# Optimization experiments

Measured on AMD Instinct MI355X. Metric: run time of the kernel, lower is better.

The kernel has to match this reference:

```python
"""One layer of a chunk-causal hybrid encoder trunk with parallel head groups (Hymba-style).

Inputs:  x (BATCH, SEQ, D_MODEL) float32 plus per-layer parameters stacked on a leading DEPTH axis.
Output:  (BATCH, SEQ, D_MODEL) float32.

Per layer:
  h = RMSNorm(x)
  p = h @ W_in   (one combined projection; columns partitioned among head groups)
    group A (forgetting attention, 8 heads x 64): q, k, v, per-head forget-gate logits
    group B (multi-head latent attention, 8 heads): q latent, kv latent, shared rotary key
  o = concat(group A heads, group B heads) @ W_o ;  x = x + o
  x = x + W2 relu(W1 RMSNorm(x))^2
Final RMSNorm.
"""
import math
import jax, jax.numpy as jnp
from jax import lax
import numpy as np

D_MODEL = 1024
BATCH = 1
SEQ = 16384
DEPTH = 1

CHUNK = 64
Q_BLOCK = 128
EPS = 1e-6
FOX_HEADS = 8
FOX_HD = 64
FOX_W = FOX_HEADS * FOX_HD
MLA_HEADS = 8
MLA_NOPE = 64
MLA_ROPE = 32
MLA_V = 64
Q_LORA = 256
KV_LORA = 128
ROPE_THETA = 10000.0
MLA_W = MLA_HEADS * MLA_V
MIX_W = FOX_W + MLA_W
IN_SIZES = (FOX_W, FOX_W, FOX_W, FOX_HEADS, Q_LORA, KV_LORA, MLA_ROPE)
IN_COLS = int(sum(IN_SIZES))
IN_SPLITS = [int(s) for s in np.cumsum(IN_SIZES)[:-1]]
D_FF = 4 * D_MODEL


def _rmsnorm(x, g):
    xf = x.astype(jnp.float32)
    y = xf * lax.rsqrt(jnp.mean(xf * xf, axis=-1, keepdims=True) + EPS)
    return (y * g.astype(jnp.float32)).astype(x.dtype)


def _rope(x, pos):
    half = x.shape[-1] // 2
    inv = ROPE_THETA ** (-jnp.arange(half, dtype=jnp.float32) / half)
    ang = pos.astype(jnp.float32)[:, None] * inv[None, :]
    cos = jnp.cos(ang).astype(x.dtype)
    sin = jnp.sin(ang).astype(x.dtype)
    x1, x2 = x[..., :half], x[..., half:]
    return jnp.concatenate([x1 * cos - x2 * sin, x2 * cos + x1 * sin], axis=-1)


def _block_sweep(q, k, v, block_bias, scale):
    """Softmax attention swept over 128-query blocks.
    q, k: (B, H, S, dk); v: (B, H, S, dv); block_bias(i) -> additive float32 bias
    broadcastable to (B, H, Q_BLOCK, S) with -inf at masked positions."""
    b, h, s, dk = q.shape
    nb = s // Q_BLOCK
    qb = q.reshape(b, h, nb, Q_BLOCK, dk).transpose(2, 0, 1, 3, 4)

    def one(args):
        i, qi = args
        logits = jnp.einsum('bhqd,bhkd->bhqk', qi, k).astype(jnp.float32) * scale
        probs = jax.nn.softmax(logits + block_bias(i), axis=-1)
        return jnp.einsum('bhqk,bhkd->bhqd', probs.astype(v.dtype), v)

    out = lax.map(one, (jnp.arange(nb), qb))
    return out.transpose(1, 2, 0, 3, 4).reshape(b, h, s, v.shape[-1])


def _hybrid_mixer(h, pos, w_in, b_f, g_q, w_q_up, g_kv, w_kv_up, w_o):
    b, s, _ = h.shape
    p = jnp.einsum('bsd,dc->bsc', h, w_in)
    fq, fk, fv, f_logit, q_lat, kv_lat, k_rope_raw = jnp.split(p, IN_SPLITS, axis=-1)
    kpos = jnp.arange(s)

    def heads(t, nh):
        return t.reshape(b, s, nh, -1).transpose(0, 2, 1, 3)
    fq, fk, fv = heads(fq, FOX_HEADS), heads(fk, FOX_HEADS), heads(fv, FOX_HEADS)
    log_f = jax.nn.log_sigmoid((f_logit + b_f).astype(jnp.float32))
    logcum = jnp.cumsum(log_f, axis=1).transpose(0, 2, 1)

    def fox_bias(i):
        start = i * Q_BLOCK
        cq = lax.dynamic_slice_in_dim(logcum, start, Q_BLOCK, axis=2)
        qpos = start + jnp.arange(Q_BLOCK)
        mask = kpos[None, :] <= qpos[:, None]
        return jnp.where(mask, cq[..., None] - logcum[:, :, None, :], -jnp.inf)

    o_fox = _block_sweep(fq, fk, fv, fox_bias, 1.0 / math.sqrt(FOX_HD))

    cq = jnp.einsum('bsr,rc->bsc', _rmsnorm(q_lat, g_q), w_q_up)
    cq = heads(cq, MLA_HEADS)
    q_mla = jnp.concatenate([cq[..., :MLA_NOPE], _rope(cq[..., MLA_NOPE:], pos)], axis=-1)
    ckv = jnp.einsum('bsr,rc->bsc', _rmsnorm(kv_lat, g_kv), w_kv_up)
    ckv = heads(ckv, MLA_HEADS)
    k_nope, v_mla = ckv[..., :MLA_NOPE], ckv[..., MLA_NOPE:]
    k_rope = _rope(k_rope_raw, pos)[:, None]
    k_mla = jnp.concatenate(
        [k_nope, jnp.broadcast_to(k_rope, (b, MLA_HEADS, s, MLA_ROPE))], axis=-1)

    def chunk_bias(i):
        qpos = i * Q_BLOCK + jnp.arange(Q_BLOCK)
        mask = (kpos // CHUNK)[None, :] <= (qpos // CHUNK)[:, None]
        return jnp.where(mask, jnp.float32(0.0), jnp.float32(-jnp.inf))[None, None]

    o_mla = _block_sweep(q_mla, k_mla, v_mla, chunk_bias,
                         1.0 / math.sqrt(MLA_NOPE + MLA_ROPE))

    o = jnp.concatenate([o_fox, o_mla], axis=1)
    o = o.transpose(0, 2, 1, 3).reshape(b, s, MIX_W)
    return jnp.einsum('bsc,cd->bsd', o, w_o)


def setup_inputs(seed: int = 0) -> dict:
    key = jax.random.key(seed)
    ks = jax.random.split(key, 16)
    L = DEPTH

    def w(k, shape, fan_in):
        return jax.random.normal(k, shape, jnp.float32) * fan_in ** -0.5

    def gain(k, shape):
        return 1.0 + 0.05 * jax.random.normal(k, shape, jnp.float32)

    return {
        "x": jax.random.normal(ks[0], (BATCH, SEQ, D_MODEL), jnp.float32),
        "g_mix": gain(ks[1], (L, D_MODEL)),
        "w_in": w(ks[2], (L, D_MODEL, IN_COLS), D_MODEL),
        "b_f": 3.0 + 0.5 * jax.random.normal(ks[3], (L, FOX_HEADS), jnp.float32),
        "g_q": gain(ks[4], (L, Q_LORA)),
        "w_q_up": w(ks[5], (L, Q_LORA, MLA_HEADS * (MLA_NOPE + MLA_ROPE)), Q_LORA),
        "g_kv": gain(ks[6], (L, KV_LORA)),
        "w_kv_up": w(ks[7], (L, KV_LORA, MLA_HEADS * (MLA_NOPE + MLA_V)), KV_LORA),
        "w_o": w(ks[8], (L, MIX_W, D_MODEL), MIX_W),
        "g_mlp": gain(ks[9], (L, D_MODEL)),
        "w_ff1": w(ks[10], (L, D_MODEL, D_FF), D_MODEL),
        "w_ff2": w(ks[11], (L, D_FF, D_MODEL), D_FF),
        "g_final": gain(ks[12], (D_MODEL,)),
    }


def reference(x, g_mix, w_in, b_f, g_q, w_q_up, g_kv, w_kv_up, w_o,
              g_mlp, w_ff1, w_ff2, g_final):
    pos = jnp.arange(x.shape[1])
    for l in range(DEPTH):
        h = _rmsnorm(x, g_mix[l])
        x = x + _hybrid_mixer(h, pos, w_in[l], b_f[l], g_q[l], w_q_up[l],
                              g_kv[l], w_kv_up[l], w_o[l])
        h2 = _rmsnorm(x, g_mlp[l])
        u = jnp.einsum('bsd,df->bsf', h2, w_ff1[l])
        x = x + jnp.einsum('bsf,fd->bsd', jnp.square(jax.nn.relu(u)), w_ff2[l])
    return _rmsnorm(x, g_final)
```

## Files before the change

### kernel.hip

```cpp
#include <hip/hip_runtime.h>
#include <hip/hip_cooperative_groups.h>
#include <hip/hip_bf16.h>
#include <cstdio>
#include <cstdint>
#include <cmath>
namespace pg8 {
#define PG8_LAS __attribute__((address_space(3)))
typedef unsigned short bf16_t;
typedef short bf16x8 __attribute__((ext_vector_type(8)));
typedef float f32x4 __attribute__((ext_vector_type(4)));
typedef unsigned u32x4 __attribute__((ext_vector_type(4)));
constexpr int BM = 256, BK = 64, HALF = 128, HTB = HALF * BK * 2  , STAGE_BYTES = 8 * HTB, NXCD = 8, WGM = 8;

__host__ __device__ __forceinline__ int lds_byte(int r, int c) { const int st = (r >> 4) * 2 + (c >> 5), rr = r & 15, cc = c & 31, ob = rr * 64 + cc * 2; return st * 1024 + (ob ^ (((ob >> 9) & 1) << 5)); }
__host__ __device__ __forceinline__ void stage_rc(int b, int& R, int& C) { const int st = b / 1024, sb = b % 1024, swz = sb ^ (((sb >> 9) & 1) << 5); R = (st >> 1) * 16 + swz / 64; C = (st & 1) * 32 + (swz % 64) / 2; }
__host__ __device__ __forceinline__ int perm32(int rho) { const int n = rho >> 4, i = rho & 15; return 8 * (i >> 2) + 4 * n + (i & 3); }

struct Unit { int pm, pn; };
struct Gemm { const bf16_t* A; const bf16_t* Bt; int M, N, K; int lda; };

struct StaticOrder {
    int nM, nN, nwg, G, c;
    __host__ __device__ void init(int M, int N, int G_, int c_) { nM = M / BM; nN = N / BM; nwg = nM * nN; G = G_; c = c_; }
    __host__ __device__ bool next(int i, Unit& u) const {
// ... 87 lines not shown
    }
};
struct EpiIn {
    static constexpr bool PERM = true, AFTER_DRAIN = false;
    bf16_t* O; int ldc; float scale0; float* ssq; float* sskv; const float* rt; const float* bf; float* lf; int nrows;
    __device__ __forceinline__ void operator()(const f32x4 (&acc)[2][2][4][2], const Unit& u, int wr, int wc, int fr, int fq) const {
        const int row0 = u.pm * BM + wr * 64 + fr, col0 = u.pn * BM + wc * 32 + 8 * fq; const int pn = u.pn;
        const float sc = pn < 2 ? scale0 : 1.f;
#pragma unroll
        for (int ai = 0; ai < 2; ++ai)
#pragma unroll
            for (int m = 0; m < 4; ++m) { const int row = row0 + ai * HALF + m * 16; bf16_t* rowp = O + (size_t)row * ldc + col0; float s0 = 0.f, s1 = 0.f;
#pragma unroll
                for (int bj = 0; bj < 2; ++bj) { f32x4 v0 = acc[ai][bj][m][0] * sc, v1 = acc[ai][bj][m][1] * sc;
                    const float sq = ((v0[0] * v0[0] + v0[1] * v0[1]) + (v0[2] * v0[2] + v0[3] * v0[3])) + ((v1[0] * v1[0] + v1[1] * v1[1]) + (v1[2] * v1[2] + v1[3] * v1[3]));
                    if (bj == 0) s0 = sq; else s1 = sq;
                    bool store = true;
                    if (pn == 7 && bj == 1) { store = (wc == 0);
                        if (wc == 0) { const f32x4* t = (const f32x4*)(rt + (size_t)row * 32 + 8 * fq); const f32x4 t0 = t[0], t1 = t[1]; f32x4 w0, w1;
                            w0[0] = v0[0] * t0[0] - v0[1] * t0[1]; w0[1] = v0[1] * t0[0] + v0[0] * t0[1];
                            w0[2] = v0[2] * t0[2] - v0[3] * t0[3]; w0[3] = v0[3] * t0[2] + v0[2] * t0[3];
                            w1[0] = v1[0] * t1[0] - v1[1] * t1[1]; w1[1] = v1[1] * t1[0] + v1[0] * t1[1];
                            w1[2] = v1[2] * t1[2] - v1[3] * t1[3]; w1[3] = v1[3] * t1[2] + v1[2] * t1[3];
                            v0 = w0; v1 = w1; }
                        else if (wc == 1 && fq == 0) {
#pragma unroll
                            for (int e = 0; e < 8; ++e) { const float z = (e < 4 ? v0[e & 3] : v1[e & 3]) + bf[e]; lf[(size_t)e * nrows + row] = fminf(z, 0.f) - log1pf(expf(-fabsf(z))); } } }
                    if (store) { u32x4 w; w.x = cvt_pk_bf16(v0[0], v0[1]); w.y = cvt_pk_bf16(v0[2], v0[3]); w.z = cvt_pk_bf16(v1[0], v1[1]); w.w = cvt_pk_bf16(v1[2], v1[3]);
                        *(u32x4*)(rowp + bj * HALF) = w; } }
                if (pn == 6) { float s = s0 + s1; s += __shfl_xor(s, 16); s += __shfl_xor(s, 32); if (fq == 0) ssq[(size_t)row * 4 + wc] = s; }
                if (pn == 7) { float s = s0; s += __shfl_xor(s, 16); s += __shfl_xor(s, 32); if (fq == 0) sskv[(size_t)row * 4 + wc] = s; }
                asm volatile("" ::: "memory"); }
    }
};
struct EpiRes {
    static constexpr bool PERM = false, AFTER_DRAIN = false;
    const float* base; float* out; int ldc; bf16_t* ob; float* ss;
    __device__ __forceinline__ void operator()(const f32x4 (&acc)[2][2][4][2], const Unit& u, int wr, int wc, int fr, int fq) const {
        typedef unsigned u32x2v __attribute__((ext_vector_type(2)));
        const int row0 = u.pm * BM + wr * 64 + fr, col0 = u.pn * BM + wc * 32 + 4 * fq;
#pragma unroll
        for (int ai = 0; ai < 2; ++ai)
#pragma unroll
            for (int m = 0; m < 4; ++m) { const int row = row0 + ai * HALF + m * 16; const size_t off = (size_t)row * ldc + col0; float s = 0.f;
#pragma unroll
                for (int bj = 0; bj < 2; ++bj)
#pragma unroll
                    for (int n = 0; n < 2; ++n) { const f32x4 v = *(const f32x4*)(base + off + bj * HALF + n * 16) + acc[ai][bj][m][n];
                        *(f32x4*)(out + off + bj * HALF + n * 16) = v; s += (v[0] * v[0] + v[1] * v[1]) + (v[2] * v[2] + v[3] * v[3]);
                        if (ob) { u32x2v w; w.x = cvt_pk_bf16(v[0], v[1]); w.y = cvt_pk_bf16(v[2], v[3]); *(u32x2v*)(ob + off + bj * HALF + n * 16) = w; } }
                if (ss) { s += __shfl_xor(s, 16); s += __shfl_xor(s, 32); if (fq == 0) ss[(size_t)row * 16 + u.pn * 4 + wc] = s; }
                asm volatile("" ::: "memory");
            }
    }
};
struct EpiSqRelu {
    static constexpr bool PERM = true, AFTER_DRAIN = false;
    bf16_t* O; int ldc; const float* ss; float eps; float inv_n;
    __device__ __forceinline__ void operator()(const f32x4 (&acc)[2][2][4][2], const Unit& u, int wr, int wc, int fr, int fq) const {
        const int row0 = u.pm * BM + wr * 64 + fr, col0 = u.pn * BM + wc * 32 + 8 * fq;
#pragma unroll
        for (int ai = 0; ai < 2; ++ai)
#pragma unroll
            for (int m = 0; m < 4; ++m) { const int row = row0 + ai * HALF + m * 16;
                const f32x4* sp = (const f32x4*)(ss + (size_t)row * 16); const f32x4 a = sp[0], b = sp[1], c = sp[2], d = sp[3];
                const float tot = ((a[0] + a[1]) + (a[2] + a[3])) + ((b[0] + b[1]) + (b[2] + b[3])) + ((c[0] + c[1]) + (c[2] + c[3])) + ((d[0] + d[1]) + (d[2] + d[3]));
                const float rstd = 1.0f / sqrtf(tot * inv_n + eps);
#pragma unroll
                for (int bj = 0; bj < 2; ++bj) { f32x4 v0 = acc[ai][bj][m][0] * rstd, v1 = acc[ai][bj][m][1] * rstd;
#pragma unroll
                    for (int e = 0; e < 4; ++e) { const float x0 = fmaxf(v0[e], 0.f), x1 = fmaxf(v1[e], 0.f); v0[e] = x0 * x0; v1[e] = x1 * x1; }
                    u32x4 w; w.x = cvt_pk_bf16(v0[0], v0[1]); w.y = cvt_pk_bf16(v0[2], v0[3]); w.z = cvt_pk_bf16(v1[0], v1[1]); w.w = cvt_pk_bf16(v1[2], v1[3]);
                    *(u32x4*)(O + (size_t)row * ldc + col0 + bj * HALF) = w; }
                asm volatile("" ::: "memory"); }
    }
};


template <class Epi, class Sched, bool ALIGN_EPI = false, bool SP2 = false>
__device__ __forceinline__ void gemm_phase(PG8_LAS unsigned char* lds, const Gemm g, const Sched& S, const Epi& E) {
    const int tid = threadIdx.x, wid = __builtin_amdgcn_readfirstlane(tid >> 6), lane = tid & 63, wr = wid >> 2, wc = wid & 3, fr = lane & 15, fq = lane >> 4;
    const int K = g.K, nt = K / BK, lda = g.lda ? g.lda : g.K;
    unsigned voffA[2], voffB[2];
#pragma unroll
    for (int i = 0; i < 2; ++i) { int R, C; stage_rc(tid * 16 + i * 8192, R, C); const int Rb = Epi::PERM ? ((R & ~31) + perm32(R & 31)) : R;
        voffA[i] = (unsigned)(R * lda + C) * 2u; voffB[i] = (unsigned)(Rb * K + C) * 2u; }
    const size_t kstep = (size_t)(BK * 2);
    const size_t hstep = (size_t)HALF * K * 2;
    const size_t tstep = 2 * hstep;
    const size_t hstepA = (size_t)HALF * lda * 2, tstepA = 2 * hstepA;
    const unsigned ldsw = (unsigned)wid * 1024u;
    const int aoff = lds_byte(wr * 64 + fr, fq * 8), boff = lds_byte(wc * 32 + fr, fq * 8);
#define PG8_SA(b, h) (((b) * 2 + (h)) * HTB)
#define PG8_SB(b, h) ((4 + (b) * 2 + (h)) * HTB)
#define PG8_STAGE(bufoff, gbase, voff) do { _Pragma("unroll") for (int _i = 0; _i < 2; ++_i) \
        __builtin_amdgcn_global_load_lds((const unsigned*)((const char*)(gbase) + (voff)[_i]), (PG8_LAS unsigned*)(lds + (bufoff) + ldsw + _i * 8192), 16, 0, 0); } while (0)
#define PG8_LDA(dst, b, h) do { _Pragma("unroll") for (int m = 0; m < 4; ++m) _Pragma("unroll") for (int k = 0; k < 2; ++k) dst[m][k] = *(const PG8_LAS bf16x8*)(lds + PG8_SA(b, h) + aoff + m * 2048 + k * 1024); } while (0)
#define PG8_LDB(dst, b, h) do { _Pragma("unroll") for (int n = 0; n < 2; ++n) _Pragma("unroll") for (int k = 0; k < 2; ++k) dst[n][k] = *(const PG8_LAS bf16x8*)(lds + PG8_SB(b, h) + boff + n * 2048 + k * 1024); } while (0)
#define PG8_MMA(ai, bj, At, Bt) do { __builtin_amdgcn_s_setprio(1); _Pragma("unroll") for (int m = 0; m < 4; ++m) _Pragma("unroll") for (int n = 0; n < 2; ++n) _Pragma("unroll") for (int k = 0; k < 2; ++k) \
        acc[ai][bj][m][n] = __builtin_amdgcn_mfma_f32_16x16x32_bf16(Bt[n][k], At[m][k], acc[ai][bj][m][n], 0, 0, 0); __builtin_amdgcn_s_setprio(0); } while (0)
#define PG8_WAIT_V(n) asm volatile("s_waitcnt vmcnt(" #n ")" ::: "memory")
#define PG8_WAIT_L(n) asm volatile("s_waitcnt lgkmcnt(" #n ")" ::: "memory")
#define PG8_BAR __builtin_amdgcn_s_barrier()
#define PG8_SCHED __builtin_amdgcn_sched_barrier(0)
    Unit cur, nxt; int ui = 0;
    if (!S.next(0, cur)) return;
// ... 192 lines not shown
    const short one = hi ? (short)0 : (short)0x3F80;
    if (!MLA) qr[NQR - 1] = (bf16x8){one, one, one, 0, 0, 0, 0, 0};
    int t0 = 0;
    if (!MLA) {
        float nq = 0.f;
#pragma unroll
        for (int d0 = 0; d0 < 4; ++d0)
#pragma unroll
            for (int e = 0; e < 8; ++e) { const float v = __uint_as_float((unsigned)(unsigned short)qr[d0][e] << 16); nq += v * v; }
        nq += __shfl_xor(nq, 32);
#pragma unroll
        for (int o_ = 16; o_ >= 1; o_ >>= 1) nq = fmaxf(nq, __shfl_xor(nq, o_));
        if (lane == 0) wsf[0] = nq;
        asm volatile("s_waitcnt lgkmcnt(0)\n\ts_barrier" ::: "memory");
        float qm = 0.f;
#pragma unroll
        for (int w = 0; w < NW; ++w) qm = fmaxf(qm, ((const LAS3 float*)(shm + LDS_WS))[w * 64]);
        const float thr = bias_h[q0] - 170.f - 2.f * sqrtf(qm * kmax2);
        int best = 0;
        for (int tt = 1 + lane; tt <= NT - 4; tt += 64) { if (bias_h[64 * tt - 1] < thr) best = tt; }
#pragma unroll
        for (int o_ = 32; o_ >= 1; o_ >>= 1) best = max(best, __shfl_xor(best, o_));
        t0 = __builtin_amdgcn_readfirstlane(best);
        asm volatile("s_waitcnt lgkmcnt(0)\n\ts_barrier" ::: "memory");
    }
    ATT_DMA_K(t0); ATT_DMA_V(t0, (t0 & 3) * VSLOT); ATT_DMA_K(t0 + 1); ATT_DMA_K(t0 + 2);
    float mhat = 0.f, l_reg = 0.f; f32x16 o[2]; o[0] = f32x16{}; o[1] = f32x16{}; f32x16 negm = f32x16{};
    const int qrel = wid * QBLK + r32;
    const lds_cptr kp0 = (lds_cptr)shm + LDS_K + hi * 1024 + r32 * 16;
    const lds_cptr vp0 = (lds_cptr)shm + LDS_V + ((lane >> 4) & 1) * 32 + (lane & 3) * 8 + (4 * hi + ((lane & 15) >> 2)) * 64;
    f32x16 C0, C1; u32x4 pw[4]; bool resc = false;
#define ATT_TOP(t) do { if ((t) == t0 || (t) + 2 >= NT) { ATT_WAIT_BAR(0); } else if (xw) { ATT_WAIT_BAR(3); } else { ATT_WAIT_BAR(2); } \
        if ((t) + 3 < NT) ATT_DMA_K((t) + 3); if ((t) + 1 < NT) ATT_DMA_V((t) + 1, (((t) + 1) & 3) * VSLOT); } while (0)
#define ATT_MASK(C0, C1, t) do { const int kbq_ = 64 * ((t) - (NT - 4)) + 4 * hi; \
        _Pragma("unroll") for (int r = 0; r < 16; ++r) { const int kv_ = kbq_ + (r & 3) + 8 * (r >> 2); if (kv_ > qrel) C0[r] = -INFINITY; if (kv_ + 32 > qrel) C1[r] = -INFINITY; } } while (0)
#define ATT_DECIDE(C0, C1, FIRST) do { \
        float a_ = fmaxf(fmaxf(C0[0], C0[1]), C1[0]), b_ = fmaxf(fmaxf(C0[2], C0[3]), C1[1]); a_ = fmaxf(fmaxf(a_, C1[2]), C1[3]); \
        _Pragma("unroll") for (int r = 4; r < 16; r += 4) { a_ = fmaxf(fmaxf(a_, C0[r]), C0[r + 1]); b_ = fmaxf(fmaxf(b_, C0[r + 2]), C0[r + 3]); a_ = fmaxf(fmaxf(a_, C1[r]), C1[r + 1]); b_ = fmaxf(fmaxf(b_, C1[r + 2]), C1[r + 3]); } \
        float rm_ = fmaxf(a_, b_); { auto rr_ = __builtin_amdgcn_permlane32_swap(__float_as_uint(rm_), __float_as_uint(rm_), false, false); rm_ = fmaxf(__uint_as_float(rr_[0]), __uint_as_float(rr_[1])); } \
        resc = false; \
        if ((FIRST) || __any(rm_ > THRL)) { float dl_ = (FIRST) ? rm_ : fmaxf(rm_, 0.f); \
            if (!MLA) { const float nm_ = -(mhat + dl_); const unsigned h_ = cvtpk_s(nm_, 0.f) & 0xffffu; const float r1_ = nm_ - __uint_as_float(h_ << 16); const unsigned m_ = cvtpk_s(r1_, 0.f) & 0xffffu; \
                const float r2_ = r1_ - __uint_as_float(m_ << 16); const unsigned l_ = cvtpk_s(r2_, 0.f) & 0xffffu; \
                const float mn_ = -((__uint_as_float(h_ << 16) + __uint_as_float(m_ << 16)) + __uint_as_float(l_ << 16)); dl_ = mn_ - mhat; mhat = mn_; \
                if (hi == 0) qr[NQR - 1] = (bf16x8){one, one, one, (short)h_, (short)m_, (short)l_, 0, 0}; } \
            else { mhat += dl_; _Pragma("unroll") for (int r = 0; r < 16; ++r) negm[r] = -mhat; } \
            _Pragma("unroll") for (int r = 0; r < 16; ++r) { C0[r] -= dl_; C1[r] -= dl_; } \
            if (!(FIRST)) { const float f_ = __builtin_amdgcn_exp2f(-dl_); l_reg *= f_; if (hi == 0) wsf[r32] = f_; resc = true; } } } while (0)
#define ATT_RESC() do { if (resc) { \
        _Pragma("unroll") for (int i = 0; i < 4; ++i) { const f32x4 fv_ = *(const LAS3 f32x4*)(wsf + 8 * i + 4 * hi); \
            _Pragma("unroll") for (int d = 0; d < 2; ++d) { o[d][4 * i] *= fv_[0]; o[d][4 * i + 1] *= fv_[1]; o[d][4 * i + 2] *= fv_[2]; o[d][4 * i + 3] *= fv_[3]; } } } } while (0)
#define ATT_VS(tt) (vp0 + (((tt)) & 3) * VSLOT)
#define ATT_KS(tt) (kp0 + (((tt)) & 3) * KSLOT)
    if (wid < 4) {
#define ATT_STEP(t, MASKED) do { ATT_TOP(t); \
        phase_a<NDK, NQR, !MLA>(C0, C1, ATT_KS(t), qr, qx0, negm); \
        if (!MLA && (MASKED)) ATT_MASK(C0, C1, t); \
        ATT_DECIDE(C0, C1, false); ATT_SBAR(); \
        phase_b<true, true>(C0, C1, o, ATT_VS((t) - 1), pw, l_reg); \
        ATT_RESC(); } while (0)
        ATT_TOP(t0);
        phase_a<NDK, NQR, !MLA>(C0, C1, ATT_KS(t0), qr, qx0, negm);
        if (!MLA && wvis == t0) ATT_MASK(C0, C1, t0);
        ATT_DECIDE(C0, C1, true); ATT_SBAR();
        phase_b<true, false>(C0, C1, o, vp0, pw, l_reg);
        int t = t0 + 1;
        for (; t < wvis; ++t) ATT_STEP(t, false);
        if (t == wvis) { ATT_STEP(t, true); ++t; }
        { ATT_TOP(t); phase_b<false, true>(C0, C1, o, ATT_VS(t - 1), pw, l_reg); ++t; }
        for (; t <= NT + 1; ++t) { ATT_TOP(t); }
#undef ATT_STEP
    } else {
        ATT_TOP(t0);
        phase_a<NDK, NQR, !MLA>(C0, C1, ATT_KS(t0), qr, qx0, negm);
        ATT_DECIDE(C0, C1, true); ATT_SBAR();
        ATT_TOP(t0 + 1);
        phase_b<true, false>(C0, C1, o, vp0, pw, l_reg); ATT_SBAR();
        phase_a<NDK, NQR, !MLA>(C0, C1, ATT_KS(t0 + 1), qr, qx0, negm);
        ATT_DECIDE(C0, C1, false); ATT_SBAR();
        int t = t0 + 2;
#define ATT_STEP2(t, MASKED) do { ATT_TOP(t); \
        phase_b<true, true>(C0, C1, o, ATT_VS((t) - 2), pw, l_reg); \
        ATT_RESC(); ATT_SBAR(); \
        phase_a<NDK, NQR, !MLA>(C0, C1, ATT_KS(t), qr, qx0, negm); \
        if (!MLA && (MASKED)) ATT_MASK(C0, C1, t); \
        ATT_DECIDE(C0, C1, false); ATT_SBAR(); } while (0)
        for (; t < wvis; ++t) ATT_STEP2(t, false);
        ATT_STEP2(t, true); ++t;
        { ATT_TOP(t); phase_b<true, true>(C0, C1, o, ATT_VS(t - 2), pw, l_reg); ATT_RESC(); ++t; }
        { ATT_TOP(t); phase_b<false, true>(C0, C1, o, ATT_VS(t - 2), pw, l_reg); ++t; }
        for (; t <= NT + 1; ++t) { ATT_TOP(t); }
#undef ATT_STEP2
    }
    { auto rr = __builtin_amdgcn_permlane32_swap(__float_as_uint(l_reg), __float_as_uint(l_reg), false, false); l_reg = __uint_as_float(rr[0]) + __uint_as_float(rr[1]); }
    if (hi == 0) wsf[32 + r32] = 1.0f / l_reg;
    float rli[16];
#pragma unroll
    for (int i = 0; i < 4; ++i) { const f32x4 fv = *(const LAS3 f32x4*)(wsf + 32 + 8 * i + 4 * hi); rli[4 * i] = fv[0]; rli[4 * i + 1] = fv[1]; rli[4 * i + 2] = fv[2]; rli[4 * i + 3] = fv[3]; }
    u16* Ow = s.o + (size_t)(q0 + wid * QBLK) * s.op;
    { LAS3 u16* stg = (LAS3 u16*)(shm + LDS_OST) + wid * 2048;
#pragma unroll
        for (int r = 0; r < 16; ++r) { const int orow = crow(r, hi);
#pragma unroll
            for (int d0 = 0; d0 < 2; ++d0) stg[orow * 64 + d0 * 32 + r32] = (u16)(cvtpk_s(o[d0][r] * rli[r], 0.f) & 0xffffu); }
        asm volatile("s_waitcnt lgkmcnt(0)" ::: "memory");
#pragma unroll
        for (int i = 0; i < 4; ++i) { const int row = i * 8 + (lane >> 3), ch = lane & 7; const u32x4 v = *(const LAS3 u32x4*)(stg + row * 64 + ch * 8); *(u32x4*)(Ow + (size_t)row * s.op + ch * 8) = v; } }
    asm volatile("s_waitcnt lgkmcnt(0)\n\ts_barrier" ::: "memory");
#undef ATT_DMA_K
#undef ATT_DMA_V
#undef ATT_TOP
#undef ATT_MASK
#undef ATT_DECIDE
#undef ATT_RESC
#undef ATT_STEP
}
}

namespace cg = cooperative_groups;
#define LAS __attribute__((address_space(3)))
typedef unsigned short bf16;
typedef unsigned v4u __attribute__((ext_vector_type(4)));
typedef unsigned v2u __attribute__((ext_vector_type(2)));
typedef float f32x4 __attribute__((ext_vector_type(4)));
constexpr int NWAVES = 8;
constexpr int M = 16384, D = 1024, FF = 4096, NIN = 1960, NINP = 2048, QL = 256, KVL = 128, NQU = 768, NKVU = 1024;
constexpr float EPS = 1e-6f;
constexpr float LOG2E = 1.4426950408889634f;
constexpr float C2_FOX = 0.125f * LOG2E, C2_MLA = 0.10206207261596575f * LOG2E;
constexpr size_t MiB = 1u << 20;
constexpr size_t WS_WIN = 1 * MiB, WS_WQ = 5 * MiB, WS_WKV = 5 * MiB + 512 * 1024, WS_WO = 6 * MiB, WS_W1 = 8 * MiB, WS_W2 = 16 * MiB;
constexpr size_t WS_RT = 24 * MiB, WS_LF = 26 * MiB, WS_LC = 26 * MiB + 512 * 1024, WS_SS = 27 * MiB, WS_KR = 28 * MiB, WS_KB = 29 * MiB, WS_SSQ = 31 * MiB, WS_SSKV = 31 * MiB + 512 * 1024, WS_BIASF = 28 * MiB;
constexpr size_t WS_XN = 32 * MiB, WS_H = 64 * MiB, WS_P = 64 * MiB, WS_QM = 128 * MiB, WS_KVM = 152 * MiB, WS_QN = 184 * MiB, WS_O = 192 * MiB, WS_KVN = 224 * MiB, WS_END = 228 * MiB;
constexpr int RING_BYTES = 131072, LDS_BYTES = 147456;
static_assert(att::LDS_BYTES <= LDS_BYTES, "attention scratch fits the LDS allocation");

__device__ __forceinline__ unsigned f2bf(float f) { unsigned u = __builtin_bit_cast(unsigned, f); return (u + 0x7fffu + ((u >> 16) & 1u)) >> 16; }
__device__ __forceinline__ unsigned pk2(float lo, float hi) { return f2bf(lo) | (f2bf(hi) << 16); }
__device__ __forceinline__ float bf2f(unsigned short h) { return __builtin_bit_cast(float, (unsigned)h << 16); }
__device__ __forceinline__ float wave_sum(float v) {
#pragma unroll
    for (int o = 1; o < 64; o <<= 1) v += __shfl_xor(v, o);
    return v;
}
// ... 50 lines not shown
    volatile LAS unsigned* st;
};

__device__ __forceinline__ XcdBarrier xcd_barrier_post(unsigned* bar, volatile LAS unsigned* st) {
    XcdBarrier b; b.bar = bar; b.x = xb_xcc_id(); b.st = st;
    if (threadIdx.x == 0) (void)xb_add(&bar[XB_XCNT(b.x)], 1u);
    return b;
}
__device__ __forceinline__ void xcd_barrier_complete(unsigned* bar, unsigned x, unsigned& nloc, unsigned& nx) {
    const unsigned G = gridDim.x * gridDim.y * gridDim.z;
    unsigned sum, cnt, mine, sp = 0u;
    for (;;) {
        sum = 0u; cnt = 0u; mine = 0u;
#pragma unroll
        for (unsigned j = 0; j < 16; ++j) { const unsigned c = xb_ld(&bar[XB_XCNT(j)]); sum += c; cnt += (c > 0u) ? 1u : 0u; mine = (j == x) ? c : mine; }
        if (sum == G) break;
        __builtin_amdgcn_s_sleep(1);
        if ((++sp & 255u) == 0u) { if (xb_ld(&bar[XB_TMO])) break; if (sp > XB_SPIN_CAP) { atomicAdd(&bar[XB_TMO], 1u); break; } }
    }
    nloc = mine > 0u ? mine : 1u; nx = cnt > 0u ? cnt : 1u;
}

__device__ __forceinline__ void xcd_barrier(const XcdBarrier& b) {
    asm volatile("s_waitcnt vmcnt(0)" ::: "memory");
    __syncthreads();
    if (threadIdx.x == 0) {
        unsigned* bar = b.bar;
        __builtin_amdgcn_s_waitcnt(0);
        unsigned nloc = b.st[0], nx = b.st[1];
        if (nloc == 0u) { xcd_barrier_complete(bar, b.x, nloc, nx); b.st[0] = nloc; b.st[1] = nx; }
        const unsigned old = xb_add(&bar[XB_XSUB(b.x)], 1u);
        const unsigned gen = old / nloc;
        if (old + 1u == (gen + 1u) * nloc) {
            __builtin_amdgcn_fence(__ATOMIC_RELEASE, "agent");
            asm volatile("s_waitcnt vmcnt(0)" ::: "memory");
            const unsigned og = xb_add(&bar[XB_TOP], 1u);
            const unsigned tg = og / nx;
            if (og + 1u == (tg + 1u) * nx) xb_add(&bar[XB_TOPGEN], 1u);
            else XB_SPIN(xb_ld(&bar[XB_TOPGEN]) == tg, bar);
            __builtin_amdgcn_fence(__ATOMIC_ACQUIRE, "agent");
            xb_add(&bar[XB_XGEN(b.x)], 1u);
            asm volatile("s_waitcnt vmcnt(0)" ::: "memory");
        } else {
            XB_SPIN(xb_ld(&bar[XB_XGEN(b.x)]) == gen, bar);
            __builtin_amdgcn_fence(__ATOMIC_ACQUIRE, "agent");
            asm volatile("s_waitcnt vmcnt(0)" ::: "memory");
        }
    }
    __syncthreads();
}

constexpr int MISC_OFF = LDS_BYTES - 128;
constexpr size_t WS_CTL = 0, CTL_ZERO_BYTES = 64 * 1024;
constexpr int CW_KMAX = 8192, CW_QF = 8192 + 512, CW_QM = 8192 + 1024;
static_assert(att::LDS_BYTES <= MISC_OFF, "LDS map");
struct Args { const float* in[13]; float* out; unsigned char* ws; int ph_lo, ph_hi, dup, pad; };
constexpr int NPHASE = 9;

__global__ void __launch_bounds__(NWAVES * 64, 2) mk_fwd(Args args) {
    extern __shared__ __attribute__((aligned(16))) unsigned char lds_raw[];
    LAS unsigned char* lds = (LAS unsigned char*)lds_raw;
    const int G = gridDim.x, bx = blockIdx.x;
#define MK_IDS int tid = threadIdx.x; asm volatile("" : "+v"(tid)); const int lane = tid & 63, wave = __builtin_amdgcn_readfirstlane(tid >> 6); const int gw = vcu * NWAVES + wave; (void)gw; (void)lane;
    const int vcu = (G % 8 == 0) ? (bx % 8) * (G / 8) + bx / 8 : bx;
    const int NGW = G * NWAVES;
    unsigned char* ws = args.ws;
#define MKP_x ((const float*)args.in[0])
#define MKP_g_mix ((const float*)args.in[1])
#define MKP_w_in ((const float*)args.in[2])
#define MKP_b_f ((const float*)args.in[3])
#define MKP_g_q ((const float*)args.in[4])
#define MKP_w_q_up ((const float*)args.in[5])
#define MKP_g_kv ((const float*)args.in[6])
#define MKP_w_kv_up ((const float*)args.in[7])
#define MKP_w_o ((const float*)args.in[8])
#define MKP_g_mlp ((const float*)args.in[9])
#define MKP_w_ff1 ((const float*)args.in[10])
#define MKP_w_ff2 ((const float*)args.in[11])
#define MKP_g_final ((const float*)args.in[12])
#define MKP_out (args.out)
#define MKP_Win_t ((bf16*)(args.ws + WS_WIN))
#define MKP_Wq_t ((bf16*)(args.ws + WS_WQ))
#define MKP_Wkv_t ((bf16*)(args.ws + WS_WKV))
#define MKP_Wo_t ((bf16*)(args.ws + WS_WO))
#define MKP_W1_t ((bf16*)(args.ws + WS_W1))
#define MKP_W2_t ((bf16*)(args.ws + WS_W2))
#define MKP_RT ((float*)(args.ws + WS_RT))
#define MKP_LF ((float*)(args.ws + WS_LF))
#define MKP_SS ((float*)(args.ws + WS_SS))
#define MKP_SSQ ((float*)(args.ws + WS_SSQ))
#define MKP_BIASF ((float*)(args.ws + WS_BIASF))
#define MKP_SSKV ((float*)(args.ws + WS_SSKV))
#define MKP_KB ((bf16*)(args.ws + WS_KB))
#define MKP_KR ((bf16*)(args.ws + WS_KR))
#define MKP_XN ((bf16*)(args.ws + WS_XN))
#define MKP_HB ((bf16*)(args.ws + WS_H))
#define MKP_P ((bf16*)(args.ws + WS_P))
#define MKP_QM ((bf16*)(args.ws + WS_QM))
#define MKP_KVM ((bf16*)(args.ws + WS_KVM))
#define MKP_QN ((bf16*)(args.ws + WS_QN))
#define MKP_OB ((bf16*)(args.ws + WS_O))
#define MKP_KVN ((bf16*)(args.ws + WS_KVN))
    const int lo = args.ph_lo, hi = args.ph_hi;
#ifndef MK_MASK
#define MK_MASK 0x1ff
#endif
#define IN(k) (((MK_MASK >> (k)) & 1) && lo <= (k) && (k) < hi)
#define REP(k) for (int rep_ = 0; rep_ < ((args.dup == (k)) ? 2 : 1); ++rep_)
    { volatile LAS unsigned* misc = (volatile LAS unsigned*)(lds + MISC_OFF); if (threadIdx.x < 32) misc[threadIdx.x] = 0u; }
    __syncthreads();
    (void)xcd_barrier_post((unsigned*)(ws + WS_CTL), (volatile LAS unsigned*)(lds + MISC_OFF) + 8);
    if (args.ph_lo < 0) cg::this_grid().sync();
#define SEAM(k) do { if (IN(k) && IN((k) + 1)) { XcdBarrier b_; b_.bar = (unsigned*)(args.ws + WS_CTL); b_.x = xb_xcc_id(); b_.st = (volatile LAS unsigned*)(lds + MISC_OFF) + 8; xcd_barrier(b_); } } while (0)

    if (IN(0)) { MK_IDS
        LAS float* scr = (LAS float*)(lds + wave * 16384);
        constexpr int I_IN = (D / 64) * (NINP / 32), I_Q = (QL / 64) * (NQU / 32), I_KV = (KVL / 64) * (NKVU / 32), I_O = (D / 64) * (D / 32), I_1 = (D / 64) * (FF / 32), I_2 = (FF / 64) * (D / 32);
        constexpr int NITEMS = I_IN + I_Q + I_KV + I_O + I_1 + I_2;
        for (int it = gw; it < NITEMS; it += NGW) {
            int r = it;
            if (r < I_IN) { p0_transpose_item(MKP_w_in, D, NIN, NINP / 32, MKP_Win_t, 3, nullptr, scr, r, lane); continue; } r -= I_IN;
            if (r < I_Q) { p0_transpose_item(MKP_w_q_up, QL, NQU, NQU / 32, MKP_Wq_t, 1, MKP_g_q, scr, r, lane); continue; } r -= I_Q;
            if (r < I_KV) { p0_transpose_item(MKP_w_kv_up, KVL, NKVU, NKVU / 32, MKP_Wkv_t, 2, MKP_g_kv, scr, r, lane); continue; } r -= I_KV;
            if (r < I_O) { p0_transpose_item(MKP_w_o, D, D, D / 32, MKP_Wo_t, 0, nullptr, scr, r, lane); continue; } r -= I_O;
            if (r < I_1) { p0_transpose_item(MKP_w_ff1, D, FF, FF / 32, MKP_W1_t, 0, MKP_g_mlp, scr, r, lane); continue; } r -= I_1;
            p0_transpose_item(MKP_w_ff2, FF, D, D / 32, MKP_W2_t, 0, nullptr, scr, r, lane);
        }
        for (int m = gw; m < M; m += NGW) {
            const f32x4* xr = (const f32x4*)(MKP_x + (size_t)m * D) + lane; const f32x4* gr = (const f32x4*)MKP_g_mix + lane;
            f32x4 v[4]; float s2 = 0.f;
#pragma unroll
            for (int j = 0; j < 4; ++j) { v[j] = xr[64 * j]; s2 += (v[j].x * v[j].x + v[j].y * v[j].y) + (v[j].z * v[j].z + v[j].w * v[j].w); }
            const float rstd = 1.f / sqrtf(wave_sum(s2) * (1.f / D) + EPS);
            unsigned long long* o8 = (unsigned long long*)(MKP_XN + (size_t)m * D) + lane;
#pragma unroll
            for (int j = 0; j < 4; ++j) { const f32x4 g = gr[64 * j]; o8[64 * j] = (unsigned long long)pk2(v[j].x * rstd * g.x, v[j].y * rstd * g.y) | ((unsigned long long)pk2(v[j].z * rstd * g.z, v[j].w * rstd * g.w) << 32); }
        }
        for (int e = (vcu * NWAVES * 64 + tid); e < M * 16; e += G * NWAVES * 64) {
            const int m = e >> 4, i = e & 15; double inv = 1.0; for (int j = 0; j < i; ++j) inv *= 0.56234132519034908039;
            float sn, cs; sincos_d((double)m * inv, sn, cs); MKP_RT[2 * e] = cs; MKP_RT[2 * e + 1] = sn;
        }
    }
    SEAM(0);
    if (IN(1)) {
        pg8::Gemm g{MKP_XN, MKP_Win_t, M, NINP, D}; pg8::StaticOrder S; S.init(M, NINP, G, bx);
        pg8::EpiIn E{MKP_P, NINP, C2_FOX, MKP_SSQ, MKP_SSKV, MKP_RT, MKP_b_f, MKP_LF, M};
        pg8::gemm_phase<pg8::EpiIn, pg8::StaticOrder, PG8_ALIGN, PG8_SP2>(lds, g, S, E);
    }
    SEAM(1);
    if (IN(3)) { MK_IDS
        if (wave < 2) { const int job = bx + 256 * wave;
            if (job < 512 && bx < 256) { const int h = job >> 6, ti = job & 63; const f32x4* lf4 = (const f32x4*)(MKP_LF + (size_t)h * M);
                float pre = 0.f; for (int j = 0; j < ti; ++j) { const f32x4 w = lf4[j * 64 + lane]; pre += (w.x + w.y) + (w.z + w.w); }
                pre = wave_sum(pre);
                const f32x4 v = lf4[ti * 64 + lane];
                const float s1 = v.x, s2 = s1 + v.y, s3 = s2 + v.z, s4 = s3 + v.w; float inc = s4;
#pragma unroll
                for (int o = 1; o < 64; o <<= 1) { const float n = __shfl_up(inc, o); if (lane >= o) inc += n; }
                const float ex = pre + (inc - s4); const float cs[4] = {ex + s1, ex + s2, ex + s3, ex + s4};
                *(f32x4*)(MKP_BIASF + (size_t)h * M + ti * 256 + 4 * lane) = (f32x4){-cs[0] * LOG2E, -cs[1] * LOG2E, -cs[2] * LOG2E, -cs[3] * LOG2E};
                { float km = 0.f;
                  for (int e = 0; e < 4; ++e) { const v4u* kr = (const v4u*)(MKP_P + (size_t)(ti * 256 + 4 * lane + e) * NINP + 512 + h * 64); float a2 = 0.f;
#pragma unroll
                      for (int c8 = 0; c8 < 8; ++c8) { const v4u w = kr[c8]; const unsigned ww[4] = {w.x, w.y, w.z, w.w};
#pragma unroll
                          for (int q4 = 0; q4 < 4; ++q4) { const float lo_ = __builtin_bit_cast(float, ww[q4] << 16), hi_ = __builtin_bit_cast(float, ww[q4] & 0xffff0000u); a2 += lo_ * lo_ + hi_ * hi_; } }
                      km = fmaxf(km, a2); }
#pragma unroll
                  for (int o = 32; o >= 1; o >>= 1) km = fmaxf(km, __shfl_xor(km, o));
                  if (lane == 0) atomicMax((unsigned*)(args.ws + WS_CTL) + CW_KMAX + 64 * h, __builtin_bit_cast(unsigned, km)); }
#pragma unroll
                for (int e = 0; e < 4; ++e) { const float b = -cs[e] * LOG2E; const unsigned bh = f2bf(b); const float r1 = b - __builtin_bit_cast(float, bh << 16); const unsigned bm = f2bf(r1);
                    const float r2 = r1 - __builtin_bit_cast(float, bm << 16); const unsigned bl = f2bf(r2);
                    *(v4u*)(MKP_KB + ((size_t)h * M + ti * 256 + 4 * lane + e) * 8) = (v4u){bh | (bm << 16), bl | 0x3F800000u, 0x3F803F80u, 0u}; } } }
        { int kq = QL; asm volatile("" : "+s"(kq)); pg8::Gemm g{MKP_P + 1536, MKP_Wq_t, M, NQU, kq, NINP}; pg8::StaticOrder S; S.init(M, NQU, G, bx);
          pg8::EpiQm E{MKP_QM, NQU, MKP_RT, C2_MLA, MKP_SSQ, EPS};
          pg8::gemm_phase<pg8::EpiQm, pg8::StaticOrder, PG8_ALIGN, PG8_SP2>(lds, g, S, E); }
        { int kkv = KVL; asm volatile("" : "+s"(kkv)); pg8::Gemm g{MKP_P + 1792, MKP_Wkv_t, M, NKVU, kkv, NINP}; pg8::StaticOrder S; S.init(M, NKVU, G, bx);
          pg8::EpiKv E{MKP_KVM, NKVU, MKP_SSKV, EPS};
          pg8::gemm_phase<pg8::EpiKv, pg8::StaticOrder, PG8_ALIGN, PG8_SP2>(lds, g, S, E); }
    }
    SEAM(3);
    if (IN(4)) {
        const int v = (G == 256) ? vcu : bx; const int h0 = (v >> 5) & 7;
        volatile LAS unsigned* misc = (volatile LAS unsigned*)(lds + MISC_OFF);
        unsigned* ctlw = (unsigned*)(args.ws + WS_CTL);
        for (int k = 0; k < 8; ++k) { const int h = (h0 + k) & 7;
            const float kmax2 = __builtin_bit_cast(float, __hip_atomic_load(ctlw + CW_KMAX + 64 * h, __ATOMIC_RELAXED, __HIP_MEMORY_SCOPE_AGENT));
            att::Src s{MKP_P + h * 64, NINP, MKP_P + 512 + h * 64, NINP, MKP_KB + (size_t)h * M * 8, 8, MKP_P + 1024 + h * 64, NINP, MKP_OB + h * 64, D};
            for (;;) {
                if (threadIdx.x == 0) misc[0] = __hip_atomic_fetch_add(ctlw + CW_QF + 64 * h, 1u, __ATOMIC_RELAXED, __HIP_MEMORY_SCOPE_AGENT);
                __syncthreads(); const unsigned i = misc[0]; __syncthreads();
                if (i >= 64u) break;
                att::attn_unit<false>(63 - (int)i, s, lds, MKP_BIASF + (size_t)h * M, kmax2);
            } }
        asm volatile("" ::: "memory");
        for (int k = 0; k < 8; ++k) { const int h = (h0 + k) & 7;
            att::Src s{MKP_QM + h * 96, NQU, MKP_KVM + h * 64, NKVU, MKP_P + 1920, NINP, MKP_KVM + 512 + h * 64, NKVU, MKP_OB + 512 + h * 64, D};
            for (;;) {
                if (threadIdx.x == 0) misc[0] = __hip_atomic_fetch_add(ctlw + CW_QM + 64 * h, 1u, __ATOMIC_RELAXED, __HIP_MEMORY_SCOPE_AGENT);
                __syncthreads(); const unsigned i = misc[0]; __syncthreads();
                if (i >= 64u) break;
                att::attn_unit<true>(63 - (int)i, s, lds, nullptr, 0.f);
            } }
    }
    SEAM(4);
    if (IN(5)) {
        pg8::Gemm g{MKP_OB, MKP_Wo_t, M, D, D}; pg8::StaticOrder S; S.init(M, D, G, bx);
        pg8::EpiRes E{MKP_x, MKP_out, D, MKP_XN, MKP_SS};
        pg8::gemm_phase<pg8::EpiRes, pg8::StaticOrder, PG8_ALIGN, PG8_SP2>(lds, g, S, E);
    }
    SEAM(5);
    if (IN(6)) {
        pg8::Gemm g{MKP_XN, MKP_W1_t, M, FF, D}; pg8::StaticOrder S; S.init(M, FF, G, bx);
        pg8::EpiSqRelu E{MKP_HB, FF, MKP_SS, EPS, 1.f / D};
        pg8::gemm_phase<pg8::EpiSqRelu, pg8::StaticOrder, PG8_ALIGN, PG8_SP2>(lds, g, S, E);
    }
    SEAM(6);
    if (IN(7)) {
        pg8::Gemm g{MKP_HB, MKP_W2_t, M, D, FF}; pg8::StaticOrder S; S.init(M, D, G, bx);
        pg8::EpiRes E{MKP_out, MKP_out, D, nullptr, nullptr};
        pg8::gemm_phase<pg8::EpiRes, pg8::StaticOrder, PG8_ALIGN, PG8_SP2>(lds, g, S, E);
    }
    SEAM(7);
    if (IN(8)) { MK_IDS
        for (int m = gw; m < M; m += NGW) {
            f32x4* xr = (f32x4*)(MKP_out + (size_t)m * D) + lane; const f32x4* gr = (const f32x4*)MKP_g_final + lane;
            f32x4 v[4]; float s2 = 0.f;
#pragma unroll
            for (int j = 0; j < 4; ++j) { v[j] = xr[64 * j]; s2 += (v[j].x * v[j].x + v[j].y * v[j].y) + (v[j].z * v[j].z + v[j].w * v[j].w); }
            const float rstd = 1.f / sqrtf(wave_sum(s2) * (1.f / D) + EPS);
#pragma unroll
            for (int j = 0; j < 4; ++j) { const f32x4 g = gr[64 * j]; xr[64 * j] = v[j] * rstd * g; }
        }
    }
#undef IN
#undef SEAM
#undef MKP_x
#undef MKP_g_mix
#undef MKP_w_in
#undef MKP_b_f
#undef MKP_g_q
#undef MKP_w_q_up
#undef MKP_g_kv
#undef MKP_w_kv_up
#undef MKP_w_o
#undef MKP_g_mlp
#undef MKP_w_ff1
#undef MKP_w_ff2
#undef MKP_g_final
#undef MKP_out
#undef MKP_Win_t
#undef MKP_Wq_t
#undef MKP_Wkv_t
#undef MKP_Wo_t
#undef MKP_W1_t
#undef MKP_W2_t
#undef MKP_RT
#undef MKP_LF
#undef MKP_SS
#undef MKP_SSQ
#undef MKP_BIASF
#undef MKP_SSKV
#undef MKP_KB
#undef MKP_KR
#undef MKP_XN
#undef MKP_HB
#undef MKP_P
#undef MKP_QM
#undef MKP_KVM
#undef MKP_QN
#undef MKP_OB
#undef MKP_KVN
}

#ifndef MK_ONE_LAUNCH
#define MK_ONE_LAUNCH 1
#endif
extern "C" void kernel_launch(void* const* d_in, const int* in_sizes, int n_in, void* d_out, int out_size, void* d_ws, size_t ws_size, hipStream_t stream) {
    static int ready = 0;
    if (ready == 0) {
        if (n_in != 13 || in_sizes[0] != M * D || out_size != M * D || ws_size < WS_END) { fprintf(stderr, "kernel_launch: unexpected shapes (n_in %d, in0 %d, out %d, ws %zu)\n", n_in, n_in > 0 ? in_sizes[0] : -1, out_size, ws_size); ready = -1; return; }
        if (hipFuncSetAttribute((const void*)mk_fwd, hipFuncAttributeMaxDynamicSharedMemorySize, LDS_BYTES) != hipSuccess) { fprintf(stderr, "kernel_launch: hipFuncSetAttribute failed\n"); ready = -1; return; }
        ready = 1;
    }
    if (ready < 0) return;
    if (hipMemsetAsync((char*)d_ws + WS_CTL, 0, CTL_ZERO_BYTES, stream) != hipSuccess) { fprintf(stderr, "kernel_launch: hipMemsetAsync failed\n"); return; }
// ... 18 lines not shown
```

Measured before the change: 1.138 ms.

## Fuse final RMSNorm into FFN2 GEMM epilogue and tune prologue loops

Adds an EpiResNorm epilogue that computes the residual sum, publishes per-tile row sum-of-squares to global memory, spin-waits until all four column tiles of a row block have reported, then applies the final RMSNorm in registers. This removes the separate final-norm phase and its grid barrier along with a full re-read of the output. Separately, it makes the attention wave-stagger a compile-time option defaulting to off, batches four rows per wave in the initial RMSNorm, and unrolls the forget-gate prefix-sum loop by eight. The cross-workgroup spin-wait depends on all tiles of a row block being resident at once and risks stalls or deadlock if they are not.

```diff
diff --git a/kernel.hip b/kernel.hip
--- a/kernel.hip
+++ b/kernel.hip
@@ -163,6 +163,56 @@
                 if (ss) { s += __shfl_xor(s, 16); s += __shfl_xor(s, 32); if (fq == 0) ss[(size_t)row * 16 + u.pn * 4 + wc] = s; }
                 asm volatile("" ::: "memory");
             }
+    }
+};
+
+struct EpiResNorm {
+    static constexpr bool PERM = false, AFTER_DRAIN = true;
+    const float* base; float* out; int ldc; const float* g; float* xs; unsigned* cnt; float eps; float inv_n;
+    __device__ __forceinline__ void fused(f32x4 (&acc)[2][2][4][2], const Unit& u, int wr, int wc, int fr, int fq, PG8_LAS unsigned char* lds, int wid, int lane) const {
+        PG8_LAS float* Pm = (PG8_LAS float*)lds;
+        PG8_LAS float* S = (PG8_LAS float*)(lds + 4096);
+        const int row0 = u.pm * BM + wr * 64 + fr, col0 = u.pn * BM + wc * 32 + 4 * fq;
+#pragma unroll
+        for (int ai = 0; ai < 2; ++ai)
+#pragma unroll
+            for (int m = 0; m < 4; ++m) { const size_t off = (size_t)(row0 + ai * HALF + m * 16) * ldc + col0; float s = 0.f;
+#pragma unroll
+                for (int bj = 0; bj < 2; ++bj)
+#pragma unroll
+                    for (int n = 0; n < 2; ++n) { const f32x4 v = *(const f32x4*)(base + off + bj * HALF + n * 16) + acc[ai][bj][m][n]; acc[ai][bj][m][n] = v;
+                        s += (v[0] * v[0] + v[1] * v[1]) + (v[2] * v[2] + v[3] * v[3]); }
+                s += __shfl_xor(s, 16); s += __shfl_xor(s, 32);
+                if (fq == 0) Pm[(ai * HALF + wr * 64 + m * 16 + fr) * 4 + wc] = s;
+                if (m & 1) asm volatile("" ::: "memory"); }
+        asm volatile("s_waitcnt lgkmcnt(0)" ::: "memory"); __builtin_amdgcn_s_barrier(); asm volatile("" ::: "memory");
+        const int tid = wid * 64 + lane;
+        if (tid < 256) { const f32x4 p4 = *(const PG8_LAS f32x4*)(Pm + tid * 4);
+            __hip_atomic_store(xs + (size_t)(u.pm * BM + tid) * 4 + u.pn, (p4[0] + p4[1]) + (p4[2] + p4[3]), __ATOMIC_RELAXED, __HIP_MEMORY_SCOPE_AGENT);
+            asm volatile("s_waitcnt vmcnt(0)" ::: "memory");
+            if (lane == 0) __hip_atomic_fetch_add(cnt + 64 * u.pm, 1u, __ATOMIC_RELAXED, __HIP_MEMORY_SCOPE_AGENT); }
+        if (wid == 0) { unsigned sp = 0;
+            while ((unsigned)__builtin_amdgcn_readfirstlane(__hip_atomic_load(cnt + 64 * u.pm, __ATOMIC_RELAXED, __HIP_MEMORY_SCOPE_AGENT)) < 16u) { __builtin_amdgcn_s_sleep(2); if (++sp > (1u << 22)) break; }
+            __builtin_amdgcn_fence(__ATOMIC_ACQUIRE, "agent"); }
+        asm volatile("s_waitcnt vmcnt(0) lgkmcnt(0)" ::: "memory"); __builtin_amdgcn_s_barrier(); asm volatile("" ::: "memory");
+        if (tid < 256) { const float* xp = xs + (size_t)(u.pm * BM + tid) * 4;
+            const float t0 = __hip_atomic_load(xp + 0, __ATOMIC_RELAXED, __HIP_MEMORY_SCOPE_AGENT), t1 = __hip_atomic_load(xp + 1, __ATOMIC_RELAXED, __HIP_MEMORY_SCOPE_AGENT);
+            const float t2 = __hip_atomic_load(xp + 2, __ATOMIC_RELAXED, __HIP_MEMORY_SCOPE_AGENT), t3 = __hip_atomic_load(xp + 3, __ATOMIC_RELAXED, __HIP_MEMORY_SCOPE_AGENT);
+            S[tid] = 1.0f / sqrtf(((t0 + t1) + (t2 + t3)) * inv_n + eps); }
+        asm volatile("s_waitcnt vmcnt(0) lgkmcnt(0)" ::: "memory"); __builtin_amdgcn_s_barrier(); asm volatile("" ::: "memory");
+        f32x4 gv[2][2];
+#pragma unroll
+        for (int bj = 0; bj < 2; ++bj)
+#pragma unroll
+            for (int n = 0; n < 2; ++n) gv[bj][n] = *(const f32x4*)(g + col0 + bj * HALF + n * 16);
+#pragma unroll
+        for (int ai = 0; ai < 2; ++ai)
+#pragma unroll
+            for (int m = 0; m < 4; ++m) { const int r = ai * HALF + wr * 64 + m * 16 + fr; const float rs = S[r]; const size_t off = (size_t)(u.pm * BM + r) * ldc + col0;
+#pragma unroll
+                for (int bj = 0; bj < 2; ++bj)
+#pragma unroll
+                    for (int n = 0; n < 2; ++n) *(f32x4*)(out + off + bj * HALF + n * 16) = acc[ai][bj][m][n] * rs * gv[bj][n]; }
     }
 };
 struct EpiSqRelu {
@@ -461,7 +511,10 @@
             _Pragma("unroll") for (int d = 0; d < 2; ++d) { o[d][4 * i] *= fv_[0]; o[d][4 * i + 1] *= fv_[1]; o[d][4 * i + 2] *= fv_[2]; o[d][4 * i + 3] *= fv_[3]; } } } } while (0)
 #define ATT_VS(tt) (vp0 + (((tt)) & 3) * VSLOT)
 #define ATT_KS(tt) (kp0 + (((tt)) & 3) * KSLOT)
-    if (wid < 4) {
+#ifndef ATT_STAGGER
+#define ATT_STAGGER 0
+#endif
+    if (!ATT_STAGGER || wid < 4) {
 #define ATT_STEP(t, MASKED) do { ATT_TOP(t); \
         phase_a<NDK, NQR, !MLA>(C0, C1, ATT_KS(t), qr, qx0, negm); \
         if (!MLA && (MASKED)) ATT_MASK(C0, C1, t); \
@@ -477,7 +530,7 @@
         for (; t < wvis; ++t) ATT_STEP(t, false);
         if (t == wvis) { ATT_STEP(t, true); ++t; }
         { ATT_TOP(t); phase_b<false, true>(C0, C1, o, ATT_VS(t - 1), pw, l_reg); ++t; }
-        for (; t <= NT + 1; ++t) { ATT_TOP(t); }
+        for (; t <= NT + ATT_STAGGER; ++t) { ATT_TOP(t); }
 #undef ATT_STEP
     } else {
         ATT_TOP(t0);
@@ -498,7 +551,7 @@
         ATT_STEP2(t, true); ++t;
         { ATT_TOP(t); phase_b<true, true>(C0, C1, o, ATT_VS(t - 2), pw, l_reg); ATT_RESC(); ++t; }
         { ATT_TOP(t); phase_b<false, true>(C0, C1, o, ATT_VS(t - 2), pw, l_reg); ++t; }
-        for (; t <= NT + 1; ++t) { ATT_TOP(t); }
+        for (; t <= NT + ATT_STAGGER; ++t) { ATT_TOP(t); }
 #undef ATT_STEP2
     }
     { auto rr = __builtin_amdgcn_permlane32_swap(__float_as_uint(l_reg), __float_as_uint(l_reg), false, false); l_reg = __uint_as_float(rr[0]) + __uint_as_float(rr[1]); }
@@ -655,10 +708,10 @@
 
 constexpr int MISC_OFF = LDS_BYTES - 128;
 constexpr size_t WS_CTL = 0, CTL_ZERO_BYTES = 64 * 1024;
-constexpr int CW_KMAX = 8192, CW_QF = 8192 + 512, CW_QM = 8192 + 1024;
+constexpr int CW_KMAX = 8192, CW_QF = 8192 + 512, CW_QM = 8192 + 1024, CW_PCNT = 8192 + 1536;
 static_assert(att::LDS_BYTES <= MISC_OFF, "LDS map");
 struct Args { const float* in[13]; float* out; unsigned char* ws; int ph_lo, ph_hi, dup, pad; };
-constexpr int NPHASE = 9;
+constexpr int NPHASE = 8;
 
 __global__ void __launch_bounds__(NWAVES * 64, 2) mk_fwd(Args args) {
     extern __shared__ __attribute__((aligned(16))) unsigned char lds_raw[];
@@ -729,15 +782,21 @@
             if (r < I_1) { p0_transpose_item(MKP_w_ff1, D, FF, FF / 32, MKP_W1_t, 0, MKP_g_mlp, scr, r, lane); continue; } r -= I_1;
             p0_transpose_item(MKP_w_ff2, FF, D, D / 32, MKP_W2_t, 0, nullptr, scr, r, lane);
         }
-        for (int m = gw; m < M; m += NGW) {
-            const f32x4* xr = (const f32x4*)(MKP_x + (size_t)m * D) + lane; const f32x4* gr = (const f32x4*)MKP_g_mix + lane;
-            f32x4 v[4]; float s2 = 0.f;
-#pragma unroll
-            for (int j = 0; j < 4; ++j) { v[j] = xr[64 * j]; s2 += (v[j].x * v[j].x + v[j].y * v[j].y) + (v[j].z * v[j].z + v[j].w * v[j].w); }
-            const float rstd = 1.f / sqrtf(wave_sum(s2) * (1.f / D) + EPS);
-            unsigned long long* o8 = (unsigned long long*)(MKP_XN + (size_t)m * D) + lane;
-#pragma unroll
-            for (int j = 0; j < 4; ++j) { const f32x4 g = gr[64 * j]; o8[64 * j] = (unsigned long long)pk2(v[j].x * rstd * g.x, v[j].y * rstd * g.y) | ((unsigned long long)pk2(v[j].z * rstd * g.z, v[j].w * rstd * g.w) << 32); }
+        for (int m0 = gw; m0 < M; m0 += 4 * NGW) {
+            const f32x4* gr = (const f32x4*)MKP_g_mix + lane; f32x4 v[4][4]; float s2[4];
+#pragma unroll
+            for (int r = 0; r < 4; ++r) { const int m = m0 + r * NGW; const f32x4* xr = (const f32x4*)(MKP_x + (size_t)(m < M ? m : 0) * D) + lane;
+#pragma unroll
+                for (int j = 0; j < 4; ++j) v[r][j] = xr[64 * j]; }
+#pragma unroll
+            for (int r = 0; r < 4; ++r) { s2[r] = 0.f;
+#pragma unroll
+                for (int j = 0; j < 4; ++j) s2[r] += (v[r][j].x * v[r][j].x + v[r][j].y * v[r][j].y) + (v[r][j].z * v[r][j].z + v[r][j].w * v[r][j].w);
+                s2[r] = 1.f / sqrtf(wave_sum(s2[r]) * (1.f / D) + EPS); }
+#pragma unroll
+            for (int r = 0; r < 4; ++r) { const int m = m0 + r * NGW; if (m < M) { unsigned long long* o8 = (unsigned long long*)(MKP_XN + (size_t)m * D) + lane; const float rstd = s2[r];
+#pragma unroll
+                for (int j = 0; j < 4; ++j) { const f32x4 g = gr[64 * j]; o8[64 * j] = (unsigned long long)pk2(v[r][j].x * rstd * g.x, v[r][j].y * rstd * g.y) | ((unsigned long long)pk2(v[r][j].z * rstd * g.z, v[r][j].w * rstd * g.w) << 32); } } }
         }
         for (int e = (vcu * NWAVES * 64 + tid); e < M * 16; e += G * NWAVES * 64) {
             const int m = e >> 4, i = e & 15; double inv = 1.0; for (int j = 0; j < i; ++j) inv *= 0.56234132519034908039;
@@ -754,7 +813,14 @@
     if (IN(3)) { MK_IDS
         if (wave < 2) { const int job = bx + 256 * wave;
             if (job < 512 && bx < 256) { const int h = job >> 6, ti = job & 63; const f32x4* lf4 = (const f32x4*)(MKP_LF + (size_t)h * M);
-                float pre = 0.f; for (int j = 0; j < ti; ++j) { const f32x4 w = lf4[j * 64 + lane]; pre += (w.x + w.y) + (w.z + w.w); }
+                float pre = 0.f; { int j = 0; float pa[8] = {0.f, 0.f, 0.f, 0.f, 0.f, 0.f, 0.f, 0.f};
+                    for (; j + 8 <= ti; j += 8) { f32x4 w[8];
+#pragma unroll
+                        for (int u = 0; u < 8; ++u) w[u] = lf4[(j + u) * 64 + lane];
+#pragma unroll
+                        for (int u = 0; u < 8; ++u) pa[u] += (w[u].x + w[u].y) + (w[u].z + w[u].w); }
+                    for (; j < ti; ++j) { const f32x4 w = lf4[j * 64 + lane]; pa[0] += (w.x + w.y) + (w.z + w.w); }
+                    pre = ((pa[0] + pa[1]) + (pa[2] + pa[3])) + ((pa[4] + pa[5]) + (pa[6] + pa[7])); }
                 pre = wave_sum(pre);
                 const f32x4 v = lf4[ti * 64 + lane];
                 const float s1 = v.x, s2 = s1 + v.y, s3 = s2 + v.z, s4 = s3 + v.w; float inc = s4;
@@ -822,20 +888,8 @@
     SEAM(6);
     if (IN(7)) {
         pg8::Gemm g{MKP_HB, MKP_W2_t, M, D, FF}; pg8::StaticOrder S; S.init(M, D, G, bx);
-        pg8::EpiRes E{MKP_out, MKP_out, D, nullptr, nullptr};
-        pg8::gemm_phase<pg8::EpiRes, pg8::StaticOrder, PG8_ALIGN, PG8_SP2>(lds, g, S, E);
-    }
-    SEAM(7);
-    if (IN(8)) { MK_IDS
-        for (int m = gw; m < M; m += NGW) {
-            f32x4* xr = (f32x4*)(MKP_out + (size_t)m * D) + lane; const f32x4* gr = (const f32x4*)MKP_g_final + lane;
-            f32x4 v[4]; float s2 = 0.f;
-#pragma unroll
-            for (int j = 0; j < 4; ++j) { v[j] = xr[64 * j]; s2 += (v[j].x * v[j].x + v[j].y * v[j].y) + (v[j].z * v[j].z + v[j].w * v[j].w); }
-            const float rstd = 1.f / sqrtf(wave_sum(s2) * (1.f / D) + EPS);
-#pragma unroll
-            for (int j = 0; j < 4; ++j) { const f32x4 g = gr[64 * j]; xr[64 * j] = v[j] * rstd * g; }
-        }
+        pg8::EpiResNorm E{MKP_out, MKP_out, D, MKP_g_final, MKP_SSQ, (unsigned*)(args.ws + WS_CTL) + CW_PCNT, EPS, 1.f / D};
+        pg8::gemm_phase<pg8::EpiResNorm, pg8::StaticOrder, false, PG8_SP2>(lds, g, S, E);
     }
 #undef IN
 #undef SEAM
```

Result: faster. 1.078 ms (-5.3%).
